# Performance work log

Measured on AMD Instinct MI355X. Metric: run time of the kernel, lower is better.

Reference implementation:

```python
"""Hybrid streaming-encoder residual block: one layer of a post-norm DeepNorm trunk.

Inputs:
  x  (BATCH, SEQ, D_MODEL) float32      residual-stream input
  p  (DEPTH, BATCH, SEQ, 256) float32   per-layer input embeddings
  plus all learned parameters (leading DEPTH axis = per-layer).
Output:
  (BATCH, SEQ, D_MODEL) float32

Per layer: one combined input projection whose columns are partitioned between a
gated-DeltaNet head group (4 heads x 128) and a forgetting-attention head group
(8 heads x 64); both read the same normalised stream; group outputs are
concatenated and mixed by one output projection; DeepNorm post-LayerNorm;
squared-ReLU MLP plus a sigmoid-gated per-layer embedding; DeepNorm post-LayerNorm.
"""
import math
import jax
import jax.numpy as jnp
from jax import lax

D_MODEL = 1024
BATCH = 8
SEQ = 2048
DEPTH = 1

CHUNK = 64
Q_BLOCK = 128
GDN_HEADS = D_MODEL // 256
GDN_DK = 128
GDN_DV = 128
GDN_WIDTH = GDN_HEADS * GDN_DV
FOX_HEADS = D_MODEL // 128
FOX_DH = 64
FOX_WIDTH = FOX_HEADS * FOX_DH
CONV_W = 4
D_FF = 4 * D_MODEL
D_PLE = 256
LN_EPS = 1e-5
NORM_EPS = 1e-6
ALPHA = (2.0 * DEPTH) ** 0.25
BETA_INIT = (8.0 * DEPTH) ** -0.25

GDN_QK = GDN_HEADS * GDN_DK
GDN_QKV = 2 * GDN_QK + GDN_WIDTH
OFF_Z = GDN_QKV
OFF_BETA = OFF_Z + GDN_WIDTH
OFF_A = OFF_BETA + GDN_HEADS
OFF_FOX = OFF_A + GDN_HEADS
OFF_F = OFF_FOX + 3 * FOX_WIDTH
D_IN = OFF_F + FOX_HEADS


def _layer_norm(x, g, b):
    xf = x.astype(jnp.float32)
    mu = jnp.mean(xf, -1, keepdims=True)
    var = jnp.mean(jnp.square(xf - mu), -1, keepdims=True)
    return ((xf - mu) * lax.rsqrt(var + LN_EPS) * g.astype(jnp.float32) + b.astype(jnp.float32)).astype(x.dtype)


def _rms_norm(x, g):
    xf = x.astype(jnp.float32)
    return (xf * lax.rsqrt(jnp.mean(xf * xf, -1, keepdims=True) + NORM_EPS) * g.astype(jnp.float32)).astype(x.dtype)


def _l2norm(x):
    xf = x.astype(jnp.float32)
    return xf * lax.rsqrt(jnp.sum(xf * xf, -1, keepdims=True) + NORM_EPS)


def _causal_conv(x, w):
    c = x.shape[-1]
    return lax.conv_general_dilated(x, w[:, None, :], window_strides=(1,), padding=[(CONV_W - 1, 0)],
                                    dimension_numbers=('NWC', 'WIO', 'NWC'), feature_group_count=c)


def _gated_delta_rule(q, k, v, beta, log_g):
    B, T, H, dk = q.shape
    dv = v.shape[-1]
    n = T // CHUNK
    f32 = jnp.float32

    def to_chunks(a):
        a = a.reshape((B, n, CHUNK) + a.shape[2:])
        return jnp.moveaxis(a, 3, 1)

    q = to_chunks(q.astype(f32)) * (dk ** -0.5)
    k = to_chunks(k.astype(f32))
    v = to_chunks(v.astype(f32))
    beta = to_chunks(beta)
    gam = jnp.cumsum(to_chunks(log_g), axis=-1)
    idx = jnp.arange(CHUNK)
    causal = idx[:, None] >= idx[None, :]
    strict = idx[:, None] > idx[None, :]
    decay = jnp.exp(jnp.where(causal, gam[..., :, None] - gam[..., None, :], -jnp.inf))

    kk = jnp.einsum('bhnid,bhnjd->bhnij', k, k)
    a_mat = jnp.where(strict, kk * beta[..., :, None] * decay, 0.0) + jnp.eye(CHUNK, dtype=f32)
    rhs = jnp.concatenate([v * beta[..., None], k * (beta * jnp.exp(gam))[..., None]], axis=-1)
    sol = lax.linalg.triangular_solve(a_mat, rhs, left_side=True, lower=True, unit_diagonal=True)
    u, w = sol[..., :dv], sol[..., dv:]

    qk_intra = jnp.where(causal, jnp.einsum('bhnid,bhnjd->bhnij', q, k) * decay, 0.0)
    q_dec = q * jnp.exp(gam)[..., None]
    k_dec = k * jnp.exp(gam[..., -1:] - gam)[..., None]
    g_last = jnp.exp(gam[..., -1])

    xs = tuple(jnp.moveaxis(a, 2, 0) for a in (q_dec, k_dec, u, w, qk_intra, g_last))

    def step(S, inp):
        qd, kd, u_c, w_c, a_c, gl = inp
        v_new = u_c - jnp.einsum('bhck,bhkv->bhcv', w_c, S)
        o = jnp.einsum('bhck,bhkv->bhcv', qd, S) + jnp.einsum('bhij,bhjv->bhiv', a_c, v_new)
        S = S * gl[..., None, None] + jnp.einsum('bhck,bhcv->bhkv', kd, v_new)
        return S, o

    s0 = jnp.zeros((B, H, dk, dv), f32)
    _, o = lax.scan(step, s0, xs)
    o = jnp.moveaxis(o, 0, 2)
    return jnp.moveaxis(o, 1, 3).reshape(B, T, H, dv)


def _forgetting_attention(q, k, v, log_f):
    B, T, H, d = q.shape
    nb = T // Q_BLOCK
    scale = d ** -0.5
    c_all = jnp.transpose(jnp.cumsum(log_f, axis=1), (0, 2, 1))
    qb = jnp.moveaxis(q.reshape(B, nb, Q_BLOCK, H, d), 1, 0)
    cb = jnp.moveaxis(c_all.reshape(B, H, nb, Q_BLOCK), 2, 0)
    k_pos = jnp.arange(T)

    def block(args):
        i, q_i, c_i = args
        s = jnp.einsum('bqhd,bkhd->bhqk', q_i, k).astype(jnp.float32) * scale
        s = s + c_i[..., :, None] - c_all[..., None, :]
        q_pos = i * Q_BLOCK + jnp.arange(Q_BLOCK)
        s = jnp.where(k_pos[None, :] <= q_pos[:, None], s, -jnp.inf)
        attn = jax.nn.softmax(s, axis=-1)
        return jnp.einsum('bhqk,bkhd->bqhd', attn.astype(v.dtype), v)

    out = lax.map(block, (jnp.arange(nb), qb, cb))
    return jnp.moveaxis(out, 0, 1).reshape(B, T, H, d)


def setup_inputs(seed: int = 0) -> dict:
    key = jax.random.key(seed)
    ks = jax.random.split(key, 24)
    f32 = jnp.float32

    def nrm(k, shape, s):
        return jax.random.normal(k, shape, f32) * s

    x = nrm(ks[0], (BATCH, SEQ, D_MODEL), 1.0)
    p = nrm(ks[1], (DEPTH, BATCH, SEQ, D_PLE), 1.0)
    ln_in_g = 1.0 + nrm(ks[2], (D_MODEL,), 0.02)
    ln_in_b = nrm(ks[3], (D_MODEL,), 0.02)
    w_in = nrm(ks[4], (DEPTH, D_MODEL, D_IN), D_MODEL ** -0.5)
    conv_w = nrm(ks[5], (DEPTH, CONV_W, GDN_QKV), CONV_W ** -0.5)
    a_log = jnp.log(jax.random.uniform(ks[6], (DEPTH, GDN_HEADS), f32, 1.0, 16.0))
    dt = jnp.exp(jax.random.uniform(ks[7], (DEPTH, GDN_HEADS), f32, math.log(1e-3), math.log(1e-1)))
    dt_bias = dt + jnp.log(-jnp.expm1(-dt))
    gdn_norm_g = 1.0 + nrm(ks[8], (DEPTH, GDN_DV), 0.02)
    b_f = jnp.linspace(1.0, 5.0, FOX_HEADS, dtype=f32)[None, :] + nrm(ks[9], (DEPTH, FOX_HEADS), 0.1)
    fox_norm_g = 1.0 + nrm(ks[10], (DEPTH, FOX_DH), 0.02)
    w_out = nrm(ks[11], (DEPTH, D_MODEL, D_MODEL), BETA_INIT * D_MODEL ** -0.5)
    ln1_g = 1.0 + nrm(ks[12], (DEPTH, D_MODEL), 0.02)
    ln1_b = nrm(ks[13], (DEPTH, D_MODEL), 0.02)
    w_up = nrm(ks[14], (DEPTH, D_MODEL, D_FF), D_MODEL ** -0.5)
    w_down = nrm(ks[15], (DEPTH, D_FF, D_MODEL), BETA_INIT * D_FF ** -0.5)
    w_ple = nrm(ks[16], (DEPTH, D_PLE, D_MODEL), BETA_INIT * D_PLE ** -0.5)
    w_ple_gate = nrm(ks[17], (DEPTH, D_MODEL, D_MODEL), D_MODEL ** -0.5)
    b_ple_gate = nrm(ks[18], (DEPTH, D_MODEL), 0.02)
    ln2_g = 1.0 + nrm(ks[19], (DEPTH, D_MODEL), 0.02)
    ln2_b = nrm(ks[20], (DEPTH, D_MODEL), 0.02)
    return {'x': x, 'p': p, 'ln_in_g': ln_in_g, 'ln_in_b': ln_in_b, 'w_in': w_in, 'conv_w': conv_w,
            'a_log': a_log, 'dt_bias': dt_bias, 'gdn_norm_g': gdn_norm_g, 'b_f': b_f,
            'fox_norm_g': fox_norm_g, 'w_out': w_out, 'ln1_g': ln1_g, 'ln1_b': ln1_b, 'w_up': w_up,
            'w_down': w_down, 'w_ple': w_ple, 'w_ple_gate': w_ple_gate, 'b_ple_gate': b_ple_gate,
            'ln2_g': ln2_g, 'ln2_b': ln2_b}


def reference(x, p, ln_in_g, ln_in_b, w_in, conv_w, a_log, dt_bias, gdn_norm_g, b_f, fox_norm_g,
              w_out, ln1_g, ln1_b, w_up, w_down, w_ple, w_ple_gate, b_ple_gate, ln2_g, ln2_b):
    B, T, _ = x.shape
    f32 = jnp.float32
    h = _layer_norm(x, ln_in_g, ln_in_b)
    for i in range(DEPTH):
        proj = h @ w_in[i]

        qkv = jax.nn.silu(_causal_conv(proj[..., :GDN_QKV], conv_w[i]))
        gq = _l2norm(qkv[..., :GDN_QK].reshape(B, T, GDN_HEADS, GDN_DK))
        gk = _l2norm(qkv[..., GDN_QK:2 * GDN_QK].reshape(B, T, GDN_HEADS, GDN_DK))
        gv = qkv[..., 2 * GDN_QK:].reshape(B, T, GDN_HEADS, GDN_DV)
        z = proj[..., OFF_Z:OFF_BETA].reshape(B, T, GDN_HEADS, GDN_DV)
        beta = jax.nn.sigmoid(proj[..., OFF_BETA:OFF_A].astype(f32))
        log_g = -jnp.exp(a_log[i].astype(f32)) * jax.nn.softplus(proj[..., OFF_A:OFF_FOX].astype(f32) + dt_bias[i].astype(f32))
        o_gdn = _gated_delta_rule(gq, gk, gv, beta, log_g).astype(x.dtype)
        o_gdn = (_rms_norm(o_gdn, gdn_norm_g[i]) * jax.nn.silu(z)).reshape(B, T, GDN_WIDTH)

        fqkv = proj[..., OFF_FOX:OFF_F].reshape(B, T, 3, FOX_HEADS, FOX_DH)
        log_f = jax.nn.log_sigmoid(proj[..., OFF_F:].astype(f32) + b_f[i].astype(f32))
        o_fox = _forgetting_attention(fqkv[:, :, 0], fqkv[:, :, 1], fqkv[:, :, 2], log_f)
        o_fox = _rms_norm(o_fox, fox_norm_g[i]).reshape(B, T, FOX_WIDTH)

        mix = jnp.concatenate([o_gdn, o_fox], axis=-1) @ w_out[i]
        h = _layer_norm(ALPHA * h + mix, ln1_g[i], ln1_b[i])

        ff = jnp.square(jax.nn.relu(h @ w_up[i])) @ w_down[i]
        ple = (p[i] @ w_ple[i]) * jax.nn.sigmoid(h @ w_ple_gate[i] + b_ple_gate[i])
        h = _layer_norm(ALPHA * h + ff + ple, ln2_g[i], ln2_b[i])
    return h
```

## Files before the change

### kernel.hip

```cpp
#include <hip/hip_runtime.h>
#include <hip/hip_cooperative_groups.h>
#include <cstdio>
namespace cg = cooperative_groups;

typedef unsigned short bf16_t;
typedef short bf16x8 __attribute__((ext_vector_type(8)));
typedef short s16x4 __attribute__((ext_vector_type(4)));
typedef float f32x16 __attribute__((ext_vector_type(16)));
typedef float f32x4 __attribute__((ext_vector_type(4)));
typedef unsigned u32x4 __attribute__((ext_vector_type(4)));
typedef unsigned u32x2 __attribute__((ext_vector_type(2)));
typedef float f32x2v __attribute__((ext_vector_type(2)));

#define DI __device__ __forceinline__
#define MFMA32(a, b, c) __builtin_amdgcn_mfma_f32_32x32x16_bf16((a), (b), (c), 0, 0, 0)

constexpr int M_TOK = 16384, DM = 1024, TSEQ = 2048;
constexpr int NPROJ = 3840;
constexpr size_t MBy = 1u << 20;
constexpr size_t OFF_WIN = 0, OFF_WOUT = 8 * MBy, OFF_WUP = 10 * MBy, OFF_WDOWN = 18 * MBy, OFF_WG = 26 * MBy, OFF_WPLE = 28 * MBy;
constexpr size_t OFF_STATS = 28 * MBy + 512 * 1024, OFF_GLAST = 28 * MBy + 640 * 1024, OFF_BAR = 29 * MBy + 512 * 1024, OFF_CTR = OFF_BAR + 14336, OFF_CF = 28 * MBy + 768 * 1024;
constexpr size_t OFF_XBUF = 31 * MBy, OFF_PCNT = OFF_BAR + 14848;
constexpr size_t OFF_GATES = 30 * MBy, OFF_GQKV = 32 * MBy, OFF_Z = 80 * MBy, OFF_FQK = 96 * MBy, OFF_VT = 128 * MBy, OFF_HB = 144 * MBy;
constexpr size_t OFF_U = 144 * MBy, OFF_W = 160 * MBy, OFF_QD = 176 * MBy, OFF_KDT = 192 * MBy, OFF_QK = 208 * MBy;
// ... 809 lines not shown
            for (int mt = 0; mt < 2; ++mt)
#pragma unroll
                for (int g = 0; g < 4; ++g) {
                    const f32x4 ck4 = ckv[mt][g];
                    const f32x2v c01 = {ck4[0], ck4[1]}, c23 = {ck4[2], ck4[3]};
                    const f32x2v a01 = {sacc[mt][4 * g], sacc[mt][4 * g + 1]}, a23 = {sacc[mt][4 * g + 2], sacc[mt][4 * g + 3]};
                    const f32x2v s01 = a01 * csc - c01, s23 = a23 * csc - c23;
                    sacc[mt][4 * g] = s01.x; sacc[mt][4 * g + 1] = s01.y; sacc[mt][4 * g + 2] = s23.x; sacc[mt][4 * g + 3] = s23.y;
                    mx = fmaxf(fmaxf(mx, s01.x), s01.y); mx = fmaxf(fmaxf(mx, s23.x), s23.y);
                }
        }
        if (diag) {
            mx = -1e30f;
            const int qrel = q - kt * 64 - 4 * h2;
#pragma unroll
            for (int mt = 0; mt < 2; ++mt)
#pragma unroll
                for (int e = 0; e < 16; ++e) {
                    const int krel = mt * 32 + (e & 3) + 8 * (e >> 2);
                    const float sv = (krel > qrel) ? -1e30f : sacc[mt][e];
                    sacc[mt][e] = sv;
                    mx = fmaxf(mx, sv);
                }
        }
        mx = fmaxf(mx, shx(mx, 32, lane));
        if (__builtin_amdgcn_ballot_w64(mx + cq - m > 8.f) != 0ull) {
            const float mn = fmaxf(m, mx + cq);
            const float alpha = __builtin_amdgcn_exp2f(m - mn);
            m = mn;
            l *= alpha;
            const f32x2v al2 = {alpha, alpha};
#pragma unroll
            for (int dt = 0; dt < 2; ++dt)
#pragma unroll
                for (int p2 = 0; p2 < 8; ++p2) {
                    f32x2v ov = {O[dt][2 * p2], O[dt][2 * p2 + 1]};
                    ov = ov * al2;
                    O[dt][2 * p2] = ov.x; O[dt][2 * p2 + 1] = ov.y;
                }
        }
        {
            const float sh = cq - m;
            const f32x2v sh2 = {sh, sh};
            f32x2v rs2 = {0.f, 0.f};
#pragma unroll
            for (int mt = 0; mt < 2; ++mt)
#pragma unroll
                for (int p2 = 0; p2 < 8; ++p2) {
                    const f32x2v sv = {sacc[mt][2 * p2], sacc[mt][2 * p2 + 1]};
                    const f32x2v t = sv + sh2;
                    f32x2v pp; pp.x = __builtin_amdgcn_exp2f(t.x); pp.y = __builtin_amdgcn_exp2f(t.y);
                    sacc[mt][2 * p2] = pp.x; sacc[mt][2 * p2 + 1] = pp.y;
                    rs2 = rs2 + pp;
                }
            l += rs2.x + rs2.y;
        }
        {
            u32x4 vw[2][2][2];
#pragma unroll
            for (int mt = 0; mt < 2; ++mt)
#pragma unroll
                for (int s = 0; s < 2; ++s)
#pragma unroll
                    for (int dt = 0; dt < 2; ++dt) {
                        const bf16_t* vp = VTs + (dt * 32 + r) * 72 + mt * 32 + 16 * s + 4 * h2;
                        const u32x2 lo = *(const u32x2*)vp, hi = *(const u32x2*)(vp + 8);
                        vw[mt][s][dt].x = lo.x; vw[mt][s][dt].y = lo.y; vw[mt][s][dt].z = hi.x; vw[mt][s][dt].w = hi.y;
                    }
            u32x4 pw[2][2];
#pragma unroll
            for (int mt = 0; mt < 2; ++mt)
#pragma unroll
                for (int s = 0; s < 2; ++s) {
                    pw[mt][s].x = pack2(sacc[mt][8 * s + 0], sacc[mt][8 * s + 1]); pw[mt][s].y = pack2(sacc[mt][8 * s + 2], sacc[mt][8 * s + 3]);
                    pw[mt][s].z = pack2(sacc[mt][8 * s + 4], sacc[mt][8 * s + 5]); pw[mt][s].w = pack2(sacc[mt][8 * s + 6], sacc[mt][8 * s + 7]);
                }
            __builtin_amdgcn_sched_barrier(0);
#pragma unroll
            for (int mt = 0; mt < 2; ++mt)
#pragma unroll
                for (int s = 0; s < 2; ++s) {
                    const bf16x8 pf = __builtin_bit_cast(bf16x8, pw[mt][s]);
                    O[0] = MFMA32(__builtin_bit_cast(bf16x8, vw[mt][s][0]), pf, O[0]);
                    O[1] = MFMA32(__builtin_bit_cast(bf16x8, vw[mt][s][1]), pf, O[1]);
                }
        }
        if (more) {
            unsigned char* bufn = smem + ((kt + 1) & 1) * BUFB;
            bf16_t* Kn = (bf16_t*)bufn; bf16_t* VTn = Kn + 64 * 72; float* ckn = (float*)(bufn + 2 * 64 * 72 * 2);
            *(u32x4*)(Kn + srow * 72 + scol) = rk0; *(u32x4*)(Kn + (srow + 32) * 72 + scol) = rk1;
            *(u32x4*)(VTn + srow * 72 + scol) = rv0; *(u32x4*)(VTn + (srow + 32) * 72 + scol) = rv1;
            if (tid < 64) ckn[tid] = rc;
        }
        __syncthreads();
    }
    l += shx(l, 32, lane);
    const float inv = 1.f / l;
    float ss = 0.f;
#pragma unroll
    for (int e = 0; e < 16; ++e) { O[0][e] *= inv; O[1][e] *= inv; ss += O[0][e] * O[0][e] + O[1][e] * O[1][e]; }
    ss += shx(ss, 32, lane);
    const float sc = rsqrtf(ss * (1.f / 64.f) + 1e-6f);
    bf16_t* op = (bf16_t*)(P.ws + OFF_MIX) + ((size_t)b * TSEQ + q) * 1024 + 512 + hh * 64;
    const float* fg = P.in[10];
    f32x4 ggv[2][4];
#pragma unroll
    for (int dt = 0; dt < 2; ++dt)
#pragma unroll
        for (int g = 0; g < 4; ++g) ggv[dt][g] = *(const f32x4*)(fg + dt * 32 + 8 * g + 4 * h2);
#pragma unroll
    for (int dt = 0; dt < 2; ++dt)
#pragma unroll
        for (int g = 0; g < 4; ++g) {
            const int d0 = dt * 32 + 8 * g + 4 * h2;
            const f32x4 gg = ggv[dt][g];
            u32x2 o;
            o.x = pack2(O[dt][4 * g + 0] * sc * gg[0], O[dt][4 * g + 1] * sc * gg[1]); o.y = pack2(O[dt][4 * g + 2] * sc * gg[2], O[dt][4 * g + 3] * sc * gg[3]);
            *(u32x2*)(op + d0) = o;
        }
}

#define XB_TMO      128
#define XB_XCNT(j)  (256  + 64 * (j))
#define XB_XSUB(j)  (1280 + 64 * (j))
#define XB_XGEN(j)  (2304 + 64 * (j))
#define XB_TOP      3328
#define XB_TOPGEN   3392
#define XCD_BAR_WORDS 3456
#define XB_SPIN_CAP (1u << 18)
#define LAS __attribute__((address_space(3)))
DI unsigned xb_ld(unsigned* p)              { return __hip_atomic_load(p, __ATOMIC_RELAXED, __HIP_MEMORY_SCOPE_AGENT); }
DI unsigned xb_add(unsigned* p, unsigned v) { return __hip_atomic_fetch_add(p, v, __ATOMIC_RELAXED, __HIP_MEMORY_SCOPE_AGENT); }
DI unsigned xb_xcc_id() { return (unsigned)__builtin_amdgcn_s_getreg((3 << 11) | 20) & 0xFu; }
#define XB_SPIN(cond, bar) do { unsigned _sp = 0; while (cond) { __builtin_amdgcn_s_sleep(1); \
    if ((++_sp & 255u) == 0u) { if (xb_ld(&(bar)[XB_TMO])) break; if (_sp > XB_SPIN_CAP) { atomicAdd(&(bar)[XB_TMO], 1u); break; } } } } while (0)
struct XcdBarrier { unsigned* bar; unsigned x; volatile LAS unsigned* st; };
DI XcdBarrier xcd_barrier_post(unsigned* bar, volatile LAS unsigned* st, int tid0) {
    XcdBarrier b; b.bar = bar; b.x = xb_xcc_id(); b.st = st;
    if (tid0 == 0) (void)xb_add(&bar[XB_XCNT(b.x)], 1u);
    return b;
}
DI void xcd_barrier_complete(unsigned* bar, unsigned x, unsigned& nloc, unsigned& nx) {
    const unsigned G = gridDim.x * gridDim.y * gridDim.z;
    unsigned sum, cnt, mine, sp = 0u;
    for (;;) {
        sum = 0u; cnt = 0u; mine = 0u;
#pragma unroll
        for (unsigned j = 0; j < 16; ++j) { const unsigned c = xb_ld(&bar[XB_XCNT(j)]); sum += c; cnt += (c > 0u) ? 1u : 0u; mine = (j == x) ? c : mine; }
        if (sum == G) break;
        __builtin_amdgcn_s_sleep(1);
        if ((++sp & 255u) == 0u) { if (xb_ld(&bar[XB_TMO])) break; if (sp > XB_SPIN_CAP) { atomicAdd(&bar[XB_TMO], 1u); break; } }
    }
    nloc = mine > 0u ? mine : 1u; nx = cnt > 0u ? cnt : 1u;
}
DI void xcd_barrier(const XcdBarrier& b, const int wid_s) {
    asm volatile("s_waitcnt vmcnt(0)" ::: "memory");
    __syncthreads();
    if (fresh_tid(wid_s) == 0) {
        unsigned* bar = b.bar;
        __builtin_amdgcn_s_waitcnt(0);
        unsigned nloc = b.st[0], nx = b.st[1];
        if (nloc == 0u) { xcd_barrier_complete(bar, b.x, nloc, nx); b.st[0] = nloc; b.st[1] = nx; }
        const unsigned old = xb_add(&bar[XB_XSUB(b.x)], 1u);
        const unsigned gen = old / nloc;
        if (old + 1u == (gen + 1u) * nloc) {
            __builtin_amdgcn_fence(__ATOMIC_RELEASE, "agent");
            asm volatile("s_waitcnt vmcnt(0)" ::: "memory");
            const unsigned og = xb_add(&bar[XB_TOP], 1u);
            const unsigned tg = og / nx;
            if (og + 1u == (tg + 1u) * nx) xb_add(&bar[XB_TOPGEN], 1u);
            else XB_SPIN(xb_ld(&bar[XB_TOPGEN]) == tg, bar);
            __builtin_amdgcn_fence(__ATOMIC_ACQUIRE, "agent");
            xb_add(&bar[XB_XGEN(b.x)], 1u);
            asm volatile("s_waitcnt vmcnt(0)" ::: "memory");
        } else {
            XB_SPIN(xb_ld(&bar[XB_XGEN(b.x)]) == gen, bar);
            __builtin_amdgcn_fence(__ATOMIC_ACQUIRE, "agent");
            asm volatile("s_waitcnt vmcnt(0)" ::: "memory");
        }
    }
    __syncthreads();
}


template <int MODE> struct EpiLnFused {
    static constexpr bool PERM = true, AFTER_DRAIN = true;
    const float* x; const float* g_in; const float* b_in; const float* stats;
    const bf16_t* h1; const bf16_t* pg;
    float* xbuf; unsigned* cnt; const float* g; const float* b; float* outf; bf16_t* outb;
    DI void operator()(const pg8::f32x4 (&)[2][2][4][2], const pg8::Unit&, int, int, int, int) const {}
    DI void fused(pg8::f32x4 (&acc)[2][2][4][2], const pg8::Unit& u, int wr, int wc, int fr, int fq, pg8::PG8_LAS_T ldsp, int wid, int lane) const {
        float* P = (float*)(unsigned char*)ldsp;
        float* ST = P + 2048;
        const int tid = wid * 64 + lane;
        f32x4 gi[2][2], bi[2][2];
#pragma unroll
        for (int bj = 0; bj < 2; ++bj) {
            const int col = u.pn * 256 + bj * 128 + wc * 32 + 8 * fq;
            if (MODE == 0) { gi[bj][0] = *(const f32x4*)(g_in + col); gi[bj][1] = *(const f32x4*)(g_in + col + 4); bi[bj][0] = *(const f32x4*)(b_in + col); bi[bj][1] = *(const f32x4*)(b_in + col + 4); }
        }
#pragma unroll
        for (int ai = 0; ai < 2; ++ai)
#pragma unroll
            for (int m = 0; m < 4; ++m) {
                const int rt = ai * 128 + wr * 64 + m * 16 + fr, row = u.pm * 256 + rt;
                float sm = 0.f, sq = 0.f;
                float mu = 0.f, rs = 0.f;
                if (MODE == 0) { mu = stats[row * 2]; rs = stats[row * 2 + 1]; }
#pragma unroll
                for (int bj = 0; bj < 2; ++bj) {
                    const int col = u.pn * 256 + bj * 128 + wc * 32 + 8 * fq;
                    const size_t idx = (size_t)row * DM + col;
                    f32x4 v0, v1;
                    if (MODE == 0) {
                        const f32x4 x0 = *(const f32x4*)(x + idx), x1 = *(const f32x4*)(x + idx + 4);
                        v0 = ((x0 - mu) * rs * gi[bj][0] + bi[bj][0]) * ALPHA + acc[ai][bj][m][0];
                        v1 = ((x1 - mu) * rs * gi[bj][1] + bi[bj][1]) * ALPHA + acc[ai][bj][m][1];
                    } else {
                        const u32x4 w = *(const u32x4*)(pg + idx);
                        const u32x4 hw = *(const u32x4*)(h1 + idx);
                        v0 = (f32x4){bflo(hw.x), bfhi(hw.x), bflo(hw.y), bfhi(hw.y)} * ALPHA + acc[ai][bj][m][0];
                        v1 = (f32x4){bflo(hw.z), bfhi(hw.z), bflo(hw.w), bfhi(hw.w)} * ALPHA + acc[ai][bj][m][1];
                        v0[0] += bflo(w.x); v0[1] += bfhi(w.x); v0[2] += bflo(w.y); v0[3] += bfhi(w.y);
                        v1[0] += bflo(w.z); v1[1] += bfhi(w.z); v1[2] += bflo(w.w); v1[3] += bfhi(w.w);
                    }
                    acc[ai][bj][m][0] = v0; acc[ai][bj][m][1] = v1;
#pragma unroll
                    for (int e = 0; e < 4; ++e) { sm += v0[e] + v1[e]; sq += v0[e] * v0[e] + v1[e] * v1[e]; }
                }
                sm += shx(sm, 16, lane); sm += shx(sm, 32, lane);
                sq += shx(sq, 16, lane); sq += shx(sq, 32, lane);
                if (fq == 0) { P[(rt * 4 + wc) * 2] = sm; P[(rt * 4 + wc) * 2 + 1] = sq; }
            }
        __syncthreads();
        if (tid < 256) {
            const f32x4 a = *(const f32x4*)(P + tid * 8), c = *(const f32x4*)(P + tid * 8 + 4);
            float* slot = xbuf + ((size_t)(u.pm * 256 + tid) * 4 + u.pn) * 2;
            __hip_atomic_store(slot, (a[0] + a[2]) + (c[0] + c[2]), __ATOMIC_RELAXED, __HIP_MEMORY_SCOPE_AGENT);
            __hip_atomic_store(slot + 1, (a[1] + a[3]) + (c[1] + c[3]), __ATOMIC_RELAXED, __HIP_MEMORY_SCOPE_AGENT);
        }
        asm volatile("s_waitcnt vmcnt(0)" ::: "memory");
        __syncthreads();
        if (tid == 0) {
            xb_add(cnt + u.pm, 1u);
            unsigned sp = 0;
            while (xb_ld(cnt + u.pm) < 4u) { __builtin_amdgcn_s_sleep(1); if (++sp > (1u << 22)) break; }
        }
        __syncthreads();
        if (tid < 256) {
            float* slot = xbuf + (size_t)(u.pm * 256 + tid) * 8;
            float pv[8];
#pragma unroll
            for (int e = 0; e < 8; ++e) pv[e] = __hip_atomic_load(slot + e, __ATOMIC_RELAXED, __HIP_MEMORY_SCOPE_AGENT);
            const float sm = (pv[0] + pv[2]) + (pv[4] + pv[6]), sq = (pv[1] + pv[3]) + (pv[5] + pv[7]);
            const float mean = sm * (1.f / 1024.f);
            const float var = fmaxf(sq * (1.f / 1024.f) - mean * mean, 0.f);
            ST[tid * 2] = mean; ST[tid * 2 + 1] = rsqrtf(var + 1e-5f);
        }
        __syncthreads();
        f32x4 go[2][2], bo[2][2];
#pragma unroll
        for (int bj = 0; bj < 2; ++bj) {
            const int col = u.pn * 256 + bj * 128 + wc * 32 + 8 * fq;
            go[bj][0] = *(const f32x4*)(g + col); go[bj][1] = *(const f32x4*)(g + col + 4); bo[bj][0] = *(const f32x4*)(b + col); bo[bj][1] = *(const f32x4*)(b + col + 4);
        }
#pragma unroll
        for (int ai = 0; ai < 2; ++ai)
#pragma unroll
            for (int m = 0; m < 4; ++m) {
                const int rt = ai * 128 + wr * 64 + m * 16 + fr, row = u.pm * 256 + rt;
                const float mean = ST[rt * 2], rstd = ST[rt * 2 + 1];
#pragma unroll
                for (int bj = 0; bj < 2; ++bj) {
                    const int col = u.pn * 256 + bj * 128 + wc * 32 + 8 * fq;
                    const size_t idx = (size_t)row * DM + col;
                    const f32x4 o0 = (acc[ai][bj][m][0] - mean) * rstd * go[bj][0] + bo[bj][0], o1 = (acc[ai][bj][m][1] - mean) * rstd * go[bj][1] + bo[bj][1];
                    if (outf) { *(f32x4*)(outf + idx) = o0; *(f32x4*)(outf + idx + 4) = o1; }
                    if (outb) *(u32x4*)(outb + idx) = pack8(o0, o1);
                }
            }
    }
};

template <class Epi> DI void run_gemm(pg8::PG8_LAS_T lds, const bf16_t* A, const bf16_t* Bt, int N, int K, const Epi& E, const int wid_s) {
    pg8::Gemm g{A, Bt, M_TOK, N, K}; pg8::StaticOrder S; S.init(M_TOK, N, (int)gridDim.x, (int)blockIdx.x);
    pg8::gemm_phase<Epi, pg8::StaticOrder, true, true>(lds, g, S, E, wid_s);
}
__global__ void __launch_bounds__(512, 2) fwd_mega(Params P) {
    cg::grid_group grid = cg::this_grid();
    extern __shared__ __attribute__((aligned(16))) unsigned char lds[];
    pg8::PG8_LAS_T glds = (pg8::PG8_LAS_T)lds;
    volatile LAS unsigned* xb_words = (volatile LAS unsigned*)(glds + LDS_MISC);
    volatile int* s_item = (volatile int*)(lds + LDS_MISC + 16);
    const int nblk = gridDim.x, bid = blockIdx.x;
    unsigned char* ws = P.ws;

    const int wid_s = __builtin_amdgcn_readfirstlane((int)threadIdx.x >> 6);
    if (threadIdx.x < 4) xb_words[threadIdx.x] = 0u;
    __syncthreads();
    const XcdBarrier xbar = xcd_barrier_post((unsigned*)(ws + OFF_BAR), xb_words, (int)threadIdx.x);
    if (P.out == nullptr) grid.sync();

    {
    for (int base = bid * 2; base < 3584 + 4096; base += nblk * 2) {
        PHASE_IDS
        const int it = base + team;
        if (it < 3584) {
            const float* W; int K, N, mode = 0, loc, nnt; bf16_t* Wt;
            if (it < 960) { W = P.in[4]; K = 1024; N = 3600; mode = 1; Wt = (bf16_t*)(ws + OFF_WIN); loc = it; nnt = 60; }
            else if (it < 1216) { W = P.in[11]; K = 1024; N = 1024; Wt = (bf16_t*)(ws + OFF_WOUT); loc = it - 960; nnt = 16; }
            else if (it < 2240) { W = P.in[14]; K = 1024; N = 4096; Wt = (bf16_t*)(ws + OFF_WUP); loc = it - 1216; nnt = 64; }
            else if (it < 3264) { W = P.in[15]; K = 4096; N = 1024; Wt = (bf16_t*)(ws + OFF_WDOWN); loc = it - 2240; nnt = 16; }
            else if (it < 3520) { W = P.in[17]; K = 1024; N = 1024; Wt = (bf16_t*)(ws + OFF_WG); loc = it - 3264; nnt = 16; }
            else { W = P.in[16]; K = 256; N = 1024; Wt = (bf16_t*)(ws + OFF_WPLE); loc = it - 3520; nnt = 16; }
            transpose_tile(W, K, N, Wt, loc / nnt, loc % nnt, mode, (float*)smem, tt);
        } else {
            const int row = (it - 3584) * 4 + tw;
            ln_row(P.in[0] + (size_t)row * DM, P.in[2], P.in[3], nullptr, (bf16_t*)(ws + OFF_HB) + (size_t)row * DM, (float*)(ws + OFF_STATS) + row * 2, lane);
            { const f32x4 pv = *(const f32x4*)(P.in[1] + (size_t)row * 256 + lane * 4); u32x2 w; w.x = pack2(pv[0], pv[1]); w.y = pack2(pv[2], pv[3]);
              *(u32x2*)((bf16_t*)(ws + OFF_PB) + (size_t)row * 256 + lane * 4) = w; }
        }
    }
    }
    xcd_barrier(xbar, wid_s);

    { EpiProj E{ws}; run_gemm(glds, (const bf16_t*)(ws + OFF_HB), (const bf16_t*)(ws + OFF_WIN), NPROJ, DM, E, wid_s); }
    xcd_barrier(xbar, wid_s);

    for (int rep = 0; rep < NREP(2); ++rep)
    {
    for (int base = bid * 2; base < 1024 + 64; base += nblk * 2) {
        PHASE_IDS
        const int it = base + team;
        if (it < 1024) prep_chunk(P, it, smem, tt); else fox_cumsum(P, it - 1024, smem, tt);
    }
    }
    xcd_barrier(xbar, wid_s);

    for (int rep = 0; rep < NREP(3); ++rep)
    {
    for (;;) {
        PHASE_IDS
        __syncthreads();
        if (tid == 0) *s_item = atomicAdd((int*)(ws + OFF_CTR) + rep, 1);
        __syncthreads();
        const int pr = *s_item;
        if (pr >= 64 + 512) break;
        if (pr < 64) gdn_scan(P, pr * 2 + team, smem, tt);
        else { const int fj = pr - 64; fox_attn(P, (fj & 31) * 2 + team, 15 - (fj >> 5), smem, tt); }
    }
    }
    xcd_barrier(xbar, wid_s);

    { PHASE_IDS
    for (int it = bid; it < M_TOK / 8; it += nblk) {
        const int row = it * 8 + wave8;
        bf16_t* mix = (bf16_t*)(ws + OFF_MIX) + (size_t)row * DM;
        {
            const int col = lane * 8;
            const u32x4 ov = *(const u32x4*)((const bf16_t*)(ws + OFF_OG) + (size_t)row * 512 + col);
            const u32x4 zv = *(const u32x4*)((const bf16_t*)(ws + OFF_Z) + (size_t)row * 512 + col);
            float o[8] = {bflo(ov.x), bfhi(ov.x), bflo(ov.y), bfhi(ov.y), bflo(ov.z), bfhi(ov.z), bflo(ov.w), bfhi(ov.w)};
            float z[8] = {bflo(zv.x), bfhi(zv.x), bflo(zv.y), bfhi(zv.y), bflo(zv.z), bfhi(zv.z), bflo(zv.w), bfhi(zv.w)};
            float ss = 0.f;
#pragma unroll
            for (int e = 0; e < 8; ++e) ss += o[e] * o[e];
            ss += shx(ss, 1, lane); ss += shx(ss, 2, lane); ss += shx(ss, 4, lane); ss += shx(ss, 8, lane);
            const float sc = rsqrtf(ss * (1.f / 128.f) + 1e-6f);
            const float* gg = P.in[8] + (col & 127);
            float v[8];
#pragma unroll
            for (int e = 0; e < 8; ++e) v[e] = o[e] * sc * gg[e] * siluf(z[e]);
            u32x4 w; w.x = pack2(v[0], v[1]); w.y = pack2(v[2], v[3]); w.z = pack2(v[4], v[5]); w.w = pack2(v[6], v[7]);
            *(u32x4*)(mix + col) = w;
        }
    }
    }
    xcd_barrier(xbar, wid_s);

    { EpiLnFused<0> E{P.in[0], P.in[2], P.in[3], (const float*)(ws + OFF_STATS), nullptr, nullptr, (float*)(ws + OFF_XBUF), (unsigned*)(ws + OFF_PCNT), P.in[12], P.in[13], nullptr, (bf16_t*)(ws + OFF_H1B)};
      run_gemm(glds, (const bf16_t*)(ws + OFF_MIX), (const bf16_t*)(ws + OFF_WOUT), DM, DM, E, wid_s); }
    xcd_barrier(xbar, wid_s);

    { EpiUp E{(bf16_t*)(ws + OFF_FFB)}; run_gemm(glds, (const bf16_t*)(ws + OFF_H1B), (const bf16_t*)(ws + OFF_WUP), 4096, DM, E, wid_s); }
    { EpiGate E{(bf16_t*)(ws + OFF_PG), P.in[18]}; run_gemm(glds, (const bf16_t*)(ws + OFF_H1B), (const bf16_t*)(ws + OFF_WG), DM, DM, E, wid_s); }
    { EpiPle E{(bf16_t*)(ws + OFF_PG)}; run_gemm(glds, (const bf16_t*)(ws + OFF_PB), (const bf16_t*)(ws + OFF_WPLE), DM, 256, E, wid_s); }
    xcd_barrier(xbar, wid_s);

    { EpiLnFused<1> E{nullptr, nullptr, nullptr, nullptr, (const bf16_t*)(ws + OFF_H1B), (const bf16_t*)(ws + OFF_PG), (float*)(ws + OFF_XBUF) + (size_t)M_TOK * 8, (unsigned*)(ws + OFF_PCNT) + 64, P.in[19], P.in[20], P.out, nullptr};
      run_gemm(glds, (const bf16_t*)(ws + OFF_FFB), (const bf16_t*)(ws + OFF_WDOWN), DM, 4096, E, wid_s); }
}

extern "C" void kernel_launch(void* const* d_in, const int* in_sizes, int n_in, void* d_out, int out_size, void* d_ws, size_t ws_size, hipStream_t stream) {
    static int grid_blocks = 0;
    if (!grid_blocks) {
        int dev = 0, cus = 0, per_cu = 0;
        (void)hipGetDevice(&dev);
        (void)hipDeviceGetAttribute(&cus, hipDeviceAttributeMultiprocessorCount, dev);
        if (hipFuncSetAttribute((const void*)fwd_mega, hipFuncAttributeMaxDynamicSharedMemorySize, LDS_BYTES) != hipSuccess) fprintf(stderr, "kernel_launch: hipFuncSetAttribute failed\n");
        (void)hipOccupancyMaxActiveBlocksPerMultiprocessor(&per_cu, (const void*)fwd_mega, 512, LDS_BYTES);
        if (per_cu < 1) fprintf(stderr, "kernel_launch: occupancy query reports %d blocks per CU\n", per_cu);
        (void)hipGetLastError();
        grid_blocks = cus;
        if (ws_size < 232 * MBy) fprintf(stderr, "kernel_launch: workspace too small (%zu)\n", ws_size);
    }
    Params p{};
    for (int i = 0; i < 21; ++i) p.in[i] = (const float*)d_in[i];
    p.out = (float*)d_out; p.ws = (unsigned char*)d_ws;
    (void)hipMemsetAsync((unsigned char*)d_ws + OFF_BAR, 0, 16384, stream);
    void* args[] = {&p};
    hipError_t e = hipLaunchCooperativeKernel((void*)fwd_mega, dim3(grid_blocks), dim3(512), args, LDS_BYTES, stream);
    if (e != hipSuccess) fprintf(stderr, "cooperative launch failed: %s (grid %d)\n", hipGetErrorString(e), grid_blocks);
}
```

Before: 720.1 us.

## Defer non-critical weight transposes into the projection GEMM's tail slack

```diff
diff --git a/kernel.hip b/kernel.hip
--- a/kernel.hip
+++ b/kernel.hip
@@ -1135,20 +1135,16 @@
     if (P.out == nullptr) grid.sync();
 
     {
-    for (int base = bid * 2; base < 3584 + 4096; base += nblk * 2) {
+    for (int base = bid * 2; base < 1984 + 4096; base += nblk * 2) {
         PHASE_IDS
         const int it = base + team;
-        if (it < 3584) {
-            const float* W; int K, N, mode = 0, loc, nnt; bf16_t* Wt;
-            if (it < 960) { W = P.in[4]; K = 1024; N = 3600; mode = 1; Wt = (bf16_t*)(ws + OFF_WIN); loc = it; nnt = 60; }
-            else if (it < 1216) { W = P.in[11]; K = 1024; N = 1024; Wt = (bf16_t*)(ws + OFF_WOUT); loc = it - 960; nnt = 16; }
-            else if (it < 2240) { W = P.in[14]; K = 1024; N = 4096; Wt = (bf16_t*)(ws + OFF_WUP); loc = it - 1216; nnt = 64; }
-            else if (it < 3264) { W = P.in[15]; K = 4096; N = 1024; Wt = (bf16_t*)(ws + OFF_WDOWN); loc = it - 2240; nnt = 16; }
-            else if (it < 3520) { W = P.in[17]; K = 1024; N = 1024; Wt = (bf16_t*)(ws + OFF_WG); loc = it - 3264; nnt = 16; }
-            else { W = P.in[16]; K = 256; N = 1024; Wt = (bf16_t*)(ws + OFF_WPLE); loc = it - 3520; nnt = 16; }
-            transpose_tile(W, K, N, Wt, loc / nnt, loc % nnt, mode, (float*)smem, tt);
+        if (it < 960) {
+            transpose_tile(P.in[4], 1024, 3600, (bf16_t*)(ws + OFF_WIN), it / 60, it % 60, 1, (float*)smem, tt);
+        } else if (it < 1984) {
+            const int loc = it - 960;
+            transpose_tile(P.in[15], 4096, 1024, (bf16_t*)(ws + OFF_WDOWN), loc / 16, loc % 16, 0, (float*)smem, tt);
         } else {
-            const int row = (it - 3584) * 4 + tw;
+            const int row = (it - 1984) * 4 + tw;
             ln_row(P.in[0] + (size_t)row * DM, P.in[2], P.in[3], nullptr, (bf16_t*)(ws + OFF_HB) + (size_t)row * DM, (float*)(ws + OFF_STATS) + row * 2, lane);
             { const f32x4 pv = *(const f32x4*)(P.in[1] + (size_t)row * 256 + lane * 4); u32x2 w; w.x = pack2(pv[0], pv[1]); w.y = pack2(pv[2], pv[3]);
               *(u32x2*)((bf16_t*)(ws + OFF_PB) + (size_t)row * 256 + lane * 4) = w; }
@@ -1158,6 +1154,24 @@
     xcd_barrier(xbar, wid_s);
 
     { EpiProj E{ws}; run_gemm(glds, (const bf16_t*)(ws + OFF_HB), (const bf16_t*)(ws + OFF_WIN), NPROJ, DM, E, wid_s); }
+    {
+        const int nun = (M_TOK / 256) * (NPROJ / 256);
+        const int maxu = (nun + nblk - 1) / nblk;
+        int first_short = nun - (maxu - 1) * nblk, nshort = nblk - first_short;
+        if (nshort <= 0) { first_short = 0; nshort = nblk; }
+        if (bid >= first_short) {
+            for (int base = (bid - first_short) * 2; base < 1600; base += nshort * 2) {
+                PHASE_IDS
+                const int j = base + team;
+                const float* W; int K, N, loc, nnt; bf16_t* Wt;
+                if (j < 256) { W = P.in[11]; K = 1024; N = 1024; Wt = (bf16_t*)(ws + OFF_WOUT); loc = j; nnt = 16; }
+                else if (j < 1280) { W = P.in[14]; K = 1024; N = 4096; Wt = (bf16_t*)(ws + OFF_WUP); loc = j - 256; nnt = 64; }
+                else if (j < 1536) { W = P.in[17]; K = 1024; N = 1024; Wt = (bf16_t*)(ws + OFF_WG); loc = j - 1280; nnt = 16; }
+                else { W = P.in[16]; K = 256; N = 1024; Wt = (bf16_t*)(ws + OFF_WPLE); loc = j - 1536; nnt = 16; }
+                transpose_tile(W, K, N, Wt, loc / nnt, loc % nnt, 0, (float*)smem, tt);
+            }
+        }
+    }
     xcd_barrier(xbar, wid_s);
 
     for (int rep = 0; rep < NREP(2); ++rep)
```

After: 715.8 us. Within noise of the previous version (-0.6%).
